# Kernel tuning notes

Hardware: AMD Instinct MI355X
Metric: run time of the kernel (lower is better)

## Reference

```python
"""One layer of a hybrid diffusion / flow-matching backbone, run for two request groups with shared weights.

Trunk layer (pre-RMSNorm, adaLN modulation, plain residual adds):
  h = RMSNorm(x) * (1 + scale1) + shift1
  x = x + gate1 * W_o( sigmoid(za) * GQA_attn(h) + sigmoid(zr) * HGRN2_bidir(h) )
  h = RMSNorm(x) * (1 + scale2) + shift2
  x = x + gate2 * ConvFFN(h)
with one combined input projection feeding both token mixers and both merge gates.
Context tokens are modulated by c_ctx and read only context; latent tokens are modulated by c,
attend in one softmax to all latent keys (2-D axial rotary) plus all cached context keys, and
start each HGRN2 direction scan from that direction's final context state.

Inputs:
  x_prompt   (BATCH, SEQ, D_MODEL)            context tokens of new requests
  x_sample   (DEC_BATCH, DEC_SEQ, D_MODEL)    noisy latent tokens (grid width GRID_W)
  c          (DEC_BATCH, D_MODEL)             conditioning vector of the denoising requests
  cache_k    (DEC_BATCH, DEPTH, PAST_LEN, N_KV_HEADS, HEAD_DIM)  normalised context keys
  cache_v    (DEC_BATCH, DEPTH, PAST_LEN, N_KV_HEADS, HEAD_DIM)  context values
  state_hgrn (DEC_BATCH, DEPTH, 2, R_HEADS, R_DK, R_DV)          final context HGRN2 state [fwd, bwd]
  c_ctx (D_MODEL,) and the layer weights.
Outputs (tuple):
  y_prompt       (BATCH, SEQ, D_MODEL)
  y_sample       (DEC_BATCH, DEC_SEQ, D_MODEL)
  new_cache_k    (BATCH, DEPTH, SEQ, N_KV_HEADS, HEAD_DIM)
  new_cache_v    (BATCH, DEPTH, SEQ, N_KV_HEADS, HEAD_DIM)
  new_state_hgrn (BATCH, DEPTH, 2, R_HEADS, R_DK, R_DV)
"""
import jax, jax.numpy as jnp
from jax import lax
import numpy as np

D_MODEL = 1024
BATCH = 16
SEQ = 256
DEPTH = 1
DEC_BATCH = 8
DEC_SEQ = 2048
PAST_LEN = 512

GRID_W = 64
HEAD_DIM = 64
N_HEADS = D_MODEL // HEAD_DIM
N_KV_HEADS = N_HEADS // 4
KV_GROUP = N_HEADS // N_KV_HEADS
ROPE_THETA = 10000.0
Q_BLOCK = 128
R_DK = 128
R_HEADS = D_MODEL // R_DK
R_DV = D_MODEL // R_HEADS
CHUNK = 64
D_FF = 2816
EPS = 1e-6
ATT_W = N_HEADS * HEAD_DIM
KV_W = N_KV_HEADS * HEAD_DIM
REC_K = R_HEADS * R_DK
REC_V = R_HEADS * R_DV
IN_WIDTHS = (ATT_W, KV_W, KV_W, REC_K, REC_K, REC_K, REC_V, REC_V, D_MODEL, D_MODEL)
IN_W = sum(IN_WIDTHS)
IN_SPLITS = tuple(int(s) for s in np.cumsum(IN_WIDTHS)[:-1])


def rmsnorm(x, gain):
    xf = x.astype(jnp.float32)
    y = xf * lax.rsqrt(jnp.mean(xf * xf, axis=-1, keepdims=True) + EPS)
    return (y * gain.astype(jnp.float32)).astype(x.dtype)


def axial_angles(n_tokens):
    rows = n_tokens // GRID_W
    row = jnp.repeat(jnp.arange(rows, dtype=jnp.float32), GRID_W)
    col = jnp.tile(jnp.arange(GRID_W, dtype=jnp.float32), rows)
    half = HEAD_DIM // 2
    inv_freq = 1.0 / (ROPE_THETA ** (jnp.arange(0, half, 2, dtype=jnp.float32) / half))
    return row[:, None] * inv_freq, col[:, None] * inv_freq


def _rotate(xa, ang):
    x1, x2 = jnp.split(xa, 2, axis=-1)
    cos = jnp.cos(ang)[None, :, None, :]
    sin = jnp.sin(ang)[None, :, None, :]
    return jnp.concatenate([x1 * cos - x2 * sin, x1 * sin + x2 * cos], axis=-1)


def apply_axial_rope(x, ang_row, ang_col):
    xf = x.astype(jnp.float32)
    half = HEAD_DIM // 2
    return jnp.concatenate([_rotate(xf[..., :half], ang_row), _rotate(xf[..., half:], ang_col)], axis=-1).astype(x.dtype)


def block_attention(q, k, v):
    B, Lq = q.shape[0], q.shape[1]
    nb = Lq // Q_BLOCK
    qb = q.reshape(B, nb, Q_BLOCK, N_KV_HEADS, KV_GROUP, HEAD_DIM).transpose(1, 0, 2, 3, 4, 5)
    kf = k.astype(jnp.float32)
    vf = v.astype(jnp.float32)
    scale = HEAD_DIM ** -0.5

    def one_block(qblk):
        s = jnp.einsum("bqkgd,bskd->bkgqs", qblk.astype(jnp.float32), kf) * scale
        p = jax.nn.softmax(s, axis=-1)
        return jnp.einsum("bkgqs,bskd->bqkgd", p, vf)

    o = lax.map(one_block, qb)
    return o.transpose(1, 0, 2, 3, 4, 5).reshape(B, Lq, ATT_W).astype(q.dtype)


def chunk_recurrence(q, k, v, g, s0):
    B, L, H, _ = q.shape
    DV = v.shape[-1]
    nc = L // CHUNK

    def to_chunks(a):
        return a.reshape(B, nc, CHUNK, H, a.shape[-1]).transpose(1, 0, 3, 2, 4)

    causal = jnp.tril(jnp.ones((CHUNK, CHUNK), jnp.float32))

    def step(S, inp):
        qc, kc, vc, gc = inp
        b = jnp.cumsum(gc, axis=2)
        b_last = b[:, :, -1:, :]
        q_dec = qc * jnp.exp(b)
        k_dec = kc * jnp.exp(-b)
        scores = jnp.einsum("bhtk,bhsk->bhts", q_dec, k_dec) * causal
        o = jnp.einsum("bhts,bhsv->bhtv", scores, vc) + jnp.einsum("bhtk,bhkv->bhtv", q_dec, S)
        S_new = jnp.exp(b_last[:, :, 0, :])[..., None] * S + jnp.einsum("bhsk,bhsv->bhkv", kc * jnp.exp(b_last - b), vc)
        return S_new, o

    S_fin, o = lax.scan(step, s0.astype(jnp.float32), (to_chunks(q), to_chunks(k), to_chunks(v), to_chunks(g)))
    return o.transpose(1, 0, 3, 2, 4).reshape(B, L, H, DV), S_fin


def token_mixer(h, w_in, w_o, q_gain, k_gain, r_gain, lb, ang_row, ang_col, ctx_k, ctx_v, s0_fwd, s0_bwd):
    B, L, _ = h.shape
    f32 = jnp.float32
    aq, ak, av, rq, rf_fwd, rf_bwd, ri, rg, za, zr = jnp.split(h @ w_in, IN_SPLITS, axis=-1)
    q = rmsnorm(aq.reshape(B, L, N_HEADS, HEAD_DIM), q_gain)
    k = rmsnorm(ak.reshape(B, L, N_KV_HEADS, HEAD_DIM), k_gain)
    v = av.reshape(B, L, N_KV_HEADS, HEAD_DIM)
    if ctx_k is None:
        k_all, v_all = k, v
    else:
        q = apply_axial_rope(q, ang_row, ang_col)
        k = apply_axial_rope(k, ang_row, ang_col)
        k_all = jnp.concatenate([k, ctx_k.astype(k.dtype)], axis=1)
        v_all = jnp.concatenate([v, ctx_v.astype(v.dtype)], axis=1)
    attn = block_attention(q, k_all, v_all)
    rqf = jax.nn.silu(rq.astype(f32)).reshape(B, L, R_HEADS, R_DK) * (R_DK ** -0.5)
    rif = ri.astype(f32).reshape(B, L, R_HEADS, R_DV)

    def gates(zf, lb_d):
        f = lb_d + (1.0 - lb_d) * jax.nn.sigmoid(zf.astype(f32).reshape(B, L, R_HEADS, R_DK))
        return 1.0 - f, jnp.log(f)

    k_f, g_f = gates(rf_fwd, lb[0])
    k_b, g_b = gates(rf_bwd, lb[1])
    if s0_fwd is None:
        s0_fwd = jnp.zeros((B, R_HEADS, R_DK, R_DV), f32)
        s0_bwd = jnp.zeros((B, R_HEADS, R_DK, R_DV), f32)
    o_f, S_f = chunk_recurrence(rqf, k_f, rif, g_f, s0_fwd)
    o_b, S_b = chunk_recurrence(rqf[:, ::-1], k_b[:, ::-1], rif[:, ::-1], g_b[:, ::-1], s0_bwd)
    o_rec = rmsnorm(o_f + o_b[:, ::-1], r_gain) * jax.nn.silu(rg.astype(f32)).reshape(B, L, R_HEADS, R_DV)
    rec = o_rec.reshape(B, L, REC_V).astype(h.dtype)
    merged = jax.nn.sigmoid(za) * attn + jax.nn.sigmoid(zr) * rec
    return merged @ w_o, k, v, S_f, S_b


def conv_ffn(h, w_up, conv_w, conv_b, w_down):
    u = h @ w_up
    up = jnp.pad(u, ((0, 0), (1, 1), (0, 0)))
    u = up[:, :-2] * conv_w[0] + up[:, 1:-1] * conv_w[1] + up[:, 2:] * conv_w[2] + conv_b
    a, b = jnp.split(u, 2, axis=-1)
    return (jax.nn.silu(a) * b) @ w_down


def adaln(cond, w, b):
    mod = (jax.nn.silu(cond) @ w + b).reshape(cond.shape[0], 6, D_MODEL)
    return tuple(mod[:, i][:, None, :] for i in range(6))


def setup_inputs(seed: int = 0) -> dict:
    key = jax.random.key(seed)
    ks = jax.random.split(key, 24)
    d = D_MODEL

    def nrm(k, shape, s):
        return jax.random.normal(k, shape, jnp.float32) * s

    return {
        "x_prompt": nrm(ks[0], (BATCH, SEQ, d), 1.0),
        "x_sample": nrm(ks[1], (DEC_BATCH, DEC_SEQ, d), 1.0),
        "c": nrm(ks[2], (DEC_BATCH, d), 1.0),
        "cache_k": nrm(ks[3], (DEC_BATCH, DEPTH, PAST_LEN, N_KV_HEADS, HEAD_DIM), 1.0),
        "cache_v": nrm(ks[4], (DEC_BATCH, DEPTH, PAST_LEN, N_KV_HEADS, HEAD_DIM), 1.0),
        "state_hgrn": nrm(ks[5], (DEC_BATCH, DEPTH, 2, R_HEADS, R_DK, R_DV), 0.5),
        "c_ctx": nrm(ks[6], (d,), 1.0),
        "ada_w": nrm(ks[7], (DEPTH, d, 6 * d), 0.5 * d ** -0.5),
        "ada_b": nrm(ks[8], (DEPTH, 6 * d), 0.02),
        "norm1": 1.0 + nrm(ks[9], (DEPTH, d), 0.02),
        "norm2": 1.0 + nrm(ks[10], (DEPTH, d), 0.02),
        "w_in": nrm(ks[11], (DEPTH, d, IN_W), d ** -0.5),
        "q_norm": 1.0 + nrm(ks[12], (DEPTH, HEAD_DIM), 0.02),
        "k_norm": 1.0 + nrm(ks[13], (DEPTH, HEAD_DIM), 0.02),
        "hgrn_lb_logits": nrm(ks[14], (2, DEPTH + 1, REC_K), 0.1),
        "hgrn_norm": 1.0 + nrm(ks[15], (DEPTH, R_DV), 0.02),
        "w_o": nrm(ks[16], (DEPTH, d, d), d ** -0.5),
        "w_up": nrm(ks[17], (DEPTH, d, 2 * D_FF), d ** -0.5),
        "conv_w": nrm(ks[18], (DEPTH, 3, 2 * D_FF), 3 ** -0.5),
        "conv_b": nrm(ks[19], (DEPTH, 2 * D_FF), 0.02),
        "w_down": nrm(ks[20], (DEPTH, D_FF, d), D_FF ** -0.5),
        "final_norm": 1.0 + nrm(ks[21], (d,), 0.02),
    }


def reference(x_prompt, x_sample, c, cache_k, cache_v, state_hgrn, c_ctx, ada_w, ada_b, norm1, norm2,
              w_in, q_norm, k_norm, hgrn_lb_logits, hgrn_norm, w_o, w_up, conv_w, conv_b, w_down, final_norm):
    lb_all = jnp.cumsum(jax.nn.softmax(hgrn_lb_logits.astype(jnp.float32), axis=1), axis=1)
    ang_row, ang_col = axial_angles(x_sample.shape[1])
    xp, xs = x_prompt, x_sample
    new_k, new_v, new_s = [], [], []
    for l in range(DEPTH):
        lb = lb_all[:, l].reshape(2, R_HEADS, R_DK)
        sh1, sc1, g1, sh2, sc2, g2 = adaln(c_ctx[None, :], ada_w[l], ada_b[l])
        h = rmsnorm(xp, norm1[l]) * (1.0 + sc1) + sh1
        out, k_c, v_c, s_f, s_b = token_mixer(h, w_in[l], w_o[l], q_norm[l], k_norm[l], hgrn_norm[l], lb,
                                              None, None, None, None, None, None)
        xp = xp + g1 * out
        h = rmsnorm(xp, norm2[l]) * (1.0 + sc2) + sh2
        xp = xp + g2 * conv_ffn(h, w_up[l], conv_w[l], conv_b[l], w_down[l])
        new_k.append(k_c)
        new_v.append(v_c)
        new_s.append(jnp.stack([s_f, s_b], axis=1).astype(xp.dtype))
        sh1, sc1, g1, sh2, sc2, g2 = adaln(c, ada_w[l], ada_b[l])
        h = rmsnorm(xs, norm1[l]) * (1.0 + sc1) + sh1
        out, _, _, _, _ = token_mixer(h, w_in[l], w_o[l], q_norm[l], k_norm[l], hgrn_norm[l], lb,
                                      ang_row, ang_col, cache_k[:, l], cache_v[:, l],
                                      state_hgrn[:, l, 0], state_hgrn[:, l, 1])
        xs = xs + g1 * out
        h = rmsnorm(xs, norm2[l]) * (1.0 + sc2) + sh2
        xs = xs + g2 * conv_ffn(h, w_up[l], conv_w[l], conv_b[l], w_down[l])
    y_prompt = rmsnorm(xp, final_norm)
    y_sample = rmsnorm(xs, final_norm)
    new_cache_k = jnp.stack(new_k, axis=1)
    new_cache_v = jnp.stack(new_v, axis=1)
    new_state_hgrn = jnp.stack(new_s, axis=1)
    return (y_prompt, y_sample, new_cache_k, new_cache_v, new_state_hgrn)
```

## Files before the change

### kernel.hip

```cpp
#include <hip/hip_runtime.h>
#include <hip/hip_cooperative_groups.h>
#include <hip/hip_bf16.h>
#include <cstdio>
#include <cstdint>
#include <cmath>
namespace cg = cooperative_groups;

constexpr int DM = 1024, NPR = 4096  , MTOT = 20480, MH = 10240  ;
constexpr int INW = 8704, DFF = 2816, UPW = 5632;
constexpr int KVP = 256;
constexpr float EPS = 1e-6f;
constexpr float QSCALE = 0.125f * 1.4426950408889634f;

#define GAS __attribute__((address_space(1)))
#define LAS __attribute__((address_space(3)))
typedef unsigned short bf16_t;
typedef float f32x2 __attribute__((ext_vector_type(2)));
typedef unsigned u32x2 __attribute__((ext_vector_type(2)));
typedef float f32x16 __attribute__((ext_vector_type(16)));

__device__ __forceinline__ float bf2f(unsigned short h) { return __uint_as_float(((unsigned)h) << 16); }
__device__ __forceinline__ float bflo(unsigned w) { return __uint_as_float(w << 16); }
__device__ __forceinline__ float bfhi(unsigned w) { return __uint_as_float(w & 0xffff0000u); }
__device__ __forceinline__ float fsigmoid(float x) { return __builtin_amdgcn_rcpf(1.0f + __expf(-x)); }
// ... 198 lines not shown
#pragma unroll
        for (int ai = 0; ai < 2; ++ai)
#pragma unroll
            for (int m = 0; m < 4; ++m) { const int r = ai * HALF + wr * 64 + m * 16 + fr; const unsigned off = (unsigned)(r * DM + col0); float ss = 0.f;
#pragma unroll
                for (int bj = 0; bj < 2; ++bj)
#pragma unroll
                    for (int n = 0; n < 2; ++n) { const f32x4 b = *(const f32x4*)(base + off + 32 * bj + 16 * n); const f32x4 gt = *(const f32x4*)(gp + 32 * bj + 16 * n); const f32x4 gg = *(const f32x4*)(gm + 32 * bj + 16 * n);
                        const f32x4 x1 = b + gt * acc[ai][bj][m][n];
                        *(f32x4*)(ob + off + 32 * bj + 16 * n) = x1; *(u32x2*)(hb + off + 32 * bj + 16 * n) = pk4(x1 * gg);
                        ss += (x1[0] * x1[0] + x1[1] * x1[1]) + (x1[2] * x1[2] + x1[3] * x1[3]); }
                ss += __shfl_xor(ss, 16); ss += __shfl_xor(ss, 32);
                if (fq == 0) atomicAdd(rs + r, ss);
                EPI_FENCE(); }
    }
};

struct EpiUp {
    static constexpr bool PERM = false, AFTER_DRAIN = false;
    bf16_t* O; int ldc; const float* rowss; const float* shw; int hf;
    __device__ __forceinline__ void operator()(const f32x4 (&acc)[2][2][4][2], const Unit& u, int wr, int wc, int fr, int fq) const {
        const int grow0 = hf * MH + u.pm * BM; const int mi = mod_of_row(grow0);
        bf16_t* base = O + (size_t)(u.pm * BM) * ldc + u.pn * BM + wc * 64; const float* sp = shw + mi * UPW + u.pn * BM + wc * 64 + 4 * fq; const float* rs = rowss + grow0;
#pragma unroll
        for (int ai = 0; ai < 2; ++ai)
#pragma unroll
            for (int m = 0; m < 4; ++m) { const int r = ai * HALF + wr * 64 + m * 16 + fr; bf16_t* rp = base + (unsigned)(r * ldc + 4 * fq);
                const float rstd = __builtin_amdgcn_rsqf(rs[r] * (1.0f / 1024.0f) + EPS);
#pragma unroll
                for (int bj = 0; bj < 2; ++bj)
#pragma unroll
                    for (int n = 0; n < 2; ++n) *(u32x2*)(rp + 32 * bj + 16 * n) = pk4(acc[ai][bj][m][n] * rstd + *(const f32x4*)(sp + 32 * bj + 16 * n));
                EPI_FENCE(); }
    }
};

struct EpiPlain {
    static constexpr bool PERM = false, AFTER_DRAIN = false;
    bf16_t* O; int ldc;
    __device__ __forceinline__ void operator()(const f32x4 (&acc)[2][2][4][2], const Unit& u, int wr, int wc, int fr, int fq) const {
        bf16_t* base = O + u.pn * BM + wc * 64 + 4 * fq;
#pragma unroll
        for (int ai = 0; ai < 2; ++ai)
#pragma unroll
            for (int m = 0; m < 4; ++m) { bf16_t* rp = base + (size_t)(u.pm * BM + ai * HALF + wr * 64 + m * 16 + fr) * ldc;
#pragma unroll
                for (int bj = 0; bj < 2; ++bj)
#pragma unroll
                    for (int n = 0; n < 2; ++n) *(u32x2*)(rp + 32 * bj + 16 * n) = pk4(acc[ai][bj][m][n]); }
    }
};

template <class Epi, class Sched, bool ALIGN_EPI = false, bool SP2 = false>
__device__ __forceinline__ void gemm_phase(PG8_LAS unsigned char* lds, const Gemm g, const Sched& S, const Epi& E) {
    int tid_o = threadIdx.x; asm volatile("" : "+v"(tid_o));
    const int tid = tid_o, wid = __builtin_amdgcn_readfirstlane(tid >> 6), lane = tid & 63, wr = wid >> 2, wc = wid & 3, fr = lane & 15, fq = lane >> 4;
    const int K = g.K, nt = K / BK;
    unsigned voffA[2], voffB[2];
#pragma unroll
    for (int i = 0; i < 2; ++i) { int R, C; stage_rc(tid * 16 + i * 8192, R, C); const int Rb = Epi::PERM ? ((R & ~31) + perm32(R & 31)) : R;
        voffA[i] = (unsigned)(R * K + C) * 2u; voffB[i] = (unsigned)(Rb * K + C) * 2u; }
    const size_t kstep = (size_t)(BK * 2);
    const size_t hstep = (size_t)HALF * K * 2;
    const size_t tstep = 2 * hstep;
    const unsigned ldsw = (unsigned)wid * 1024u;
    const int aoff = lds_byte(wr * 64 + fr, fq * 8), boff = lds_byte(wc * 32 + fr, fq * 8);
// ... 397 lines not shown
            asm volatile("s_waitcnt vmcnt(0)" ::: "memory");
        } else {
            XB_SPIN(xb_ld(&bar[XB_XGEN(b.x)]) == gen, bar);
            __builtin_amdgcn_fence(__ATOMIC_ACQUIRE, "agent");
            asm volatile("s_waitcnt vmcnt(0)" ::: "memory");
        }
    }
    __syncthreads();
}

struct Args { const float* in[22]; float* out; unsigned char* ws; int ph_lo, ph_hi; };

__device__ __forceinline__ void p0_transpose_item(const float* W, int K, int N, bf16_t* WT, int prow0, int lc0, LAS float* scr, int kb, int lane) {
    const int k0 = 64 * kb;
#pragma unroll 8
    for (int i = 0; i < 32; ++i) { const int kk = 2 * i + (lane >> 5); scr[kk * 33 + (lane & 31)] = W[(size_t)(k0 + kk) * N + lc0 + (lane & 31)]; }
    LDS_WAIT(); asm volatile("" ::: "memory");
    const int c = lane & 7;
#pragma unroll
    for (int j = 0; j < 4; ++j) { const int n = (lane >> 3) + 8 * j; const LAS float* s = scr + (8 * c) * 33 + n;
        v4u o; o.x = pk2(s[0 * 33], s[1 * 33]); o.y = pk2(s[2 * 33], s[3 * 33]); o.z = pk2(s[4 * 33], s[5 * 33]); o.w = pk2(s[6 * 33], s[7 * 33]);
        *(v4u*)(WT + (size_t)(prow0 + n) * K + k0 + 8 * c) = o; }
    LDS_WAIT(); asm volatile("" ::: "memory");
}

__device__ __forceinline__ void p0_prep(const __attribute__((address_space(4))) Args* a, LAS unsigned char* lds, int gw, int NGW, int wave, int lane, bool skip_ada = false) {
    LAS float* scr = (LAS float*)(lds + wave * 16384);
    unsigned char* ws = a->ws;
    const float* w_in = a->in[11]; const float* w_o = a->in[16]; const float* w_up = a->in[17]; const float* w_dn = a->in[20];
    constexpr int I_IN = 16 * 272, I_O = 16 * 32, I_UP = 16 * 176, I_DN = 44 * 32, I_T = I_IN + I_O + I_UP + I_DN, I_ADA = 96 * 16, I_ROPE = 16, I_LB = 32;
    for (int it = gw; it < I_T + I_ADA + I_ROPE + I_LB; it += NGW) {
        int r = it;
        if (r < I_T) {
            const float* W; int K, N, kb, pg; bf16_t* WT; bool isin = false;
            if (r < I_IN) { W = w_in; K = 1024; N = INW; kb = r / 272; pg = r % 272; WT = (bf16_t*)(ws + WS_WIN); isin = true; }
            else if ((r -= I_IN) < I_O) { W = w_o; K = 1024; N = 1024; kb = r / 32; pg = r % 32; WT = (bf16_t*)(ws + WS_WO); }
            else if ((r -= I_O) < I_UP) { W = w_up; K = 1024; N = UPW; kb = r / 176; pg = r % 176; WT = (bf16_t*)(ws + WS_WUP); }
            else { r -= I_UP; W = w_dn; K = DFF; N = 1024; kb = r / 32; pg = r % 32; WT = (bf16_t*)(ws + WS_WDN); }
            const int T = pg >> 3, g = pg & 7, bj = g >> 2, wc = g & 3;
            int lc0 = T * 256 + wc * 64 + bj * 32;
            if (isin && T >= 22) lc0 = (T < 26) ? 6656 + (T - 22) * 256 + wc * 64 + bj * 32 : (bj ? 7680 : 5632) + (T - 26) * 128 + wc * 32;
            p0_transpose_item(W, K, N, WT, pg * 32, lc0, scr, kb, lane);
        } else if ((r -= I_T) < I_ADA) {
            if (skip_ada) continue;
            const int g = r >> 4, kc = r & 15, n0 = g * 64 + lane, k0 = kc * 64;
            const float* c_in = a->in[2]; const float* cctx = a->in[6]; const float* adaw = a->in[7];
#pragma unroll
            for (int i = 0; i < 9; ++i) { const float cv = (i == 0) ? cctx[k0 + lane] : c_in[(i - 1) * 1024 + k0 + lane]; scr[lane * 12 + i] = fsilu(cv); }
            LDS_WAIT(); asm volatile("" ::: "memory");
            float acc[9];
#pragma unroll
            for (int i = 0; i < 9; ++i) acc[i] = 0.f;
#pragma unroll 8
            for (int kk = 0; kk < 64; ++kk) { const float w = adaw[(size_t)(k0 + kk) * 6144 + n0];
                const pg8::f32x4 s0 = *(const LAS pg8::f32x4*)(scr + kk * 12), s1 = *(const LAS pg8::f32x4*)(scr + kk * 12 + 4); const float s8 = scr[kk * 12 + 8];
                acc[0] += s0[0] * w; acc[1] += s0[1] * w; acc[2] += s0[2] * w; acc[3] += s0[3] * w; acc[4] += s1[0] * w; acc[5] += s1[1] * w; acc[6] += s1[2] * w; acc[7] += s1[3] * w; acc[8] += s8 * w; }
            float* mod = (float*)(ws + WS_MOD);
#pragma unroll
            for (int i = 0; i < 9; ++i) atomicAdd(mod + i * 6144 + n0, acc[i]);
            LDS_WAIT(); asm volatile("" ::: "memory");
        } else if ((r -= I_ADA) >= I_ROPE) {
            r -= I_ROPE; const int idx = r * 64 + lane, d = idx >> 10, cch = idx & 1023; const float* lg = a->in[14];
            ((float*)(ws + WS_LBT))[idx] = fsigmoid(lg[d * 2048 + cch] - lg[d * 2048 + 1024 + cch]);
        } else {
            const int idx = r * 64 + lane, pos = idx >> 4, i = idx & 15;
            const float invf = exp2f(-(float)i * 0.8304820237218406f); const float ang = (float)pos * invf;
            const float n = rintf(ang * 0.15915494309189535f); float rr = fmaf(-n, 6.2831854820251465f, ang); rr = fmaf(-n, -1.7484555e-7f, rr);
            float* rope = (float*)(ws + WS_ROPE); rope[idx * 2] = __cosf(rr); rope[idx * 2 + 1] = __sinf(rr);
        }
    }
}

template <int MODE> __device__ __forceinline__ void norm_row(const float* xrow, const float* gain, const float* mod, const float* adab, int shoff, int scoff, bf16_t* obf, float* of32, int lane) {
    const pg8::f32x4* xr = (const pg8::f32x4*)xrow + lane;
// ... 161 lines not shown
    KArgs ap = (KArgs)__builtin_amdgcn_kernarg_segment_ptr(); asm volatile("" : "+s"(ap)); unsigned char* const ws = ap->ws; float* const dout = ap->out; (void)ws; (void)dout;
#define AIN(i) (ap->in[i])
    const int lo = args.ph_lo, hi_ph = args.ph_hi;
    volatile LAS unsigned* bst = (volatile LAS unsigned*)(lds + RING_BYTES + 64);
    if (threadIdx.x < 2) bst[threadIdx.x] = 0u;
    __syncthreads();
    XcdBarrier xbar = xcd_barrier_post((unsigned*)(args.ws + WS_BAR), bst);
    cg::grid_group grid = cg::this_grid();
#ifndef PHMASK
#define PHMASK 0xFFFF
#endif
#define PEN(j) (((PHMASK) >> (j)) & 1)
#ifndef DUPMASK
#define DUPMASK 0
#endif
#define DUP(j) (((DUPMASK) >> (j)) & 1)
#define IN(k) (lo <= (k) && (k) < hi_ph)
#define SEAM(k) do { if (IN(k) && IN((k) + 1)) { if (lo < 0) grid.sync();     xcd_barrier(xbar); } } while (0)

    if (IN(0)) { PH_IDS(); p0_prep(ap, lds, gw, NGW, wave, lane); SEAM(0); }

    if (IN(1)) { PH_IDS(); const int hf = 0; const int rep_ = 0; (void)hf; (void)rep_;

            const float* adab = AIN(8); const float* mod = WSF(WS_MOD);
            do_norm1(ap, 0, gw, NGW, lane, true, true);
            if (hf == 0) { float* modb = WSF(WS_MODB); for (int i = gw * 64 + lane; i < 9 * 6144; i += NGW * 64) modb[i] = mod[i] + adab[i % 6144];
                float* gam = WSF(WS_GAM); const float* n2 = AIN(10); for (int i = gw * 64 + lane; i < 9 * 1024; i += NGW * 64) { const int b = i >> 10, cc = i & 1023; gam[i] = n2[cc] * (1.0f + mod[b * 6144 + 4096 + cc] + adab[4096 + cc]); }
                float* shw = WSF(WS_SHW); const bf16_t* WUP = WSB(WS_WUP);
                for (int p = gw; p < UPW; p += NGW) {
                    const v4u w0 = *(const v4u*)(WUP + (size_t)p * DM + 16 * lane), w1 = *(const v4u*)(WUP + (size_t)p * DM + 16 * lane + 8);
                    float wv[16];
#pragma unroll
                    for (int q = 0; q < 4; ++q) { wv[2 * q] = bflo(w0[q]); wv[2 * q + 1] = bfhi(w0[q]); wv[8 + 2 * q] = bflo(w1[q]); wv[8 + 2 * q + 1] = bfhi(w1[q]); }
                    const int T = p >> 8, pl = p & 255, lc = T * 256 + ((pl >> 5) & 3) * 64 + (pl >> 7) * 32 + (pl & 31);
#pragma unroll 1
                    for (int b = 0; b < 9; ++b) { float s = 0.f;
#pragma unroll
                        for (int q = 0; q < 4; ++q) { const pg8::f32x4 a = *(const pg8::f32x4*)(mod + b * 6144 + 3072 + 16 * lane + 4 * q) + *(const pg8::f32x4*)(adab + 3072 + 16 * lane + 4 * q);
                            s += a[0] * wv[4 * q] + a[1] * wv[4 * q + 1] + a[2] * wv[4 * q + 2] + a[3] * wv[4 * q + 3]; }
                        s = wave_sum(s); if (lane == 0) shw[b * UPW + lc] = s; }
                }
            }
            SEAM(1);
    }
    if (IN(2)) { PH_IDS(); const int hf = 0; const int rep_ = 0; (void)hf; (void)rep_;

            pg8::Gemm g{h1_buf(ws, dout, hf), WSB(WS_WIN), MH, INW, DM}; pg8::StaticOrder S; S.init(MH, INW, G, bx);
            float* nck = dout + (size_t)MTOT * DM; float* ncv = nck + (size_t)NPR * KVP;
            pg8::EpiInProj E{WSB(WS_Q), WSB(WS_K), WSB(WS_V), WSB(WS_RQ), WSB(WS_GF), WSB(WS_GB), WSB(WS_RI), WSB(WS_ZA), WSB(WS_PP), nck, ncv, AIN(12), AIN(13), WSF(WS_LBT), WSF(WS_ROPE), hf};
            pg8::gemm_phase<pg8::EpiInProj, pg8::StaticOrder, true, true>(lds, g, S, E);
            { const int rem = ((MH / 256) * (INW / 256)) % G;
              if (bx >= rem) do_norm1(ap, 1, (bx - rem) * NWAVES + wave, (G - rem) * NWAVES, lane, true, false); }
            SEAM(2);
    }
    if (IN(3)) { PH_IDS(); const int hf = 0; const int rep_ = 0; (void)hf; (void)rep_;

            const int nlong = hf ? 80 : 48, nbig = hf ? 640 : 384, nshort = hf ? 0 : 256, nsmall = hf ? 0 : 256;
#ifndef DUPREC
#define DUPREC 0
#endif
#ifndef DUPATT
#define DUPATT 0
#endif
            const int ndl = DUPREC ? nlong : 0, nda = DUPATT ? nbig : 0;
            const int ntot = ndl + nda + nlong + nbig + nshort + nsmall;
            LAS int* slot = (LAS int*)(lds + RING_BYTES); unsigned* ctl = (unsigned*)(ws + WS_CTL);
            bf16_t* Qb = WSB(WS_Q); bf16_t* Kb = WSB(WS_K); bf16_t* Vb = WSB(WS_V); bf16_t* RQ = WSB(WS_RQ); bf16_t* GF = WSB(WS_GF); bf16_t* GB = WSB(WS_GB); bf16_t* RI = WSB(WS_RI);
            float* nst = dout + (size_t)MTOT * DM + 2 * (size_t)NPR * KVP;
            for (;;) {
                __syncthreads();
                if (tid == 0) *slot = (int)atomicAdd(ctl + 64 * hf + ((DUP(2) && rep_ == 0) ? 16 : 0), 1u);
                __syncthreads();
                int it = *slot;
// ... 114 lines not shown
            const float* hg = AIN(15); bf16_t* Qb = WSB(WS_Q); bf16_t* ZA = WSB(WS_ZA); bf16_t* GF = WSB(WS_GF); bf16_t* GB = WSB(WS_GB); bf16_t* PP = WSB(WS_PP); bf16_t* H = WSB(WS_H);
            for (int r = gw; r < MH; r += NGW) {
                const size_t off = (size_t)r * DM + 16 * lane;
                v4u o[2], z[2], f[2], bq[2], p[2];
#pragma unroll
                for (int e = 0; e < 2; ++e) { o[e] = *(const v4u*)(Qb + off + 8 * e); z[e] = *(const v4u*)(ZA + off + 8 * e); f[e] = *(const v4u*)(GF + off + 8 * e); bq[e] = *(const v4u*)(GB + off + 8 * e); p[e] = *(const v4u*)(PP + off + 8 * e); }
                float s[16]; float ss = 0.f;
#pragma unroll
                for (int e = 0; e < 2; ++e)
#pragma unroll
                    for (int q = 0; q < 4; ++q) { s[8 * e + 2 * q] = bflo(f[e][q]) + bflo(bq[e][q]); s[8 * e + 2 * q + 1] = bfhi(f[e][q]) + bfhi(bq[e][q]); }
#pragma unroll
                for (int q = 0; q < 16; ++q) ss += s[q] * s[q];
                ss += __shfl_xor(ss, 1); ss += __shfl_xor(ss, 2); ss += __shfl_xor(ss, 4);
                const float rs = __builtin_amdgcn_rsqf(ss * (1.0f / 128.0f) + EPS);
                const int gc = (16 * lane) & 127;
                v4u outw[2];
#pragma unroll
                for (int e = 0; e < 2; ++e)
#pragma unroll
                    for (int q = 0; q < 4; ++q) {
                        const int i0 = 8 * e + 2 * q;
                        const float m0 = bflo(o[e][q]) * bflo(z[e][q]) + bflo(p[e][q]) * (s[i0] * rs * hg[gc + i0]);
                        const float m1 = bfhi(o[e][q]) * bfhi(z[e][q]) + bfhi(p[e][q]) * (s[i0 + 1] * rs * hg[gc + i0 + 1]);
                        outw[e][q] = pk2(m0, m1);
                    }
                *(v4u*)(H + off) = outw[0]; *(v4u*)(H + off + 8) = outw[1];
            }
            SEAM(7);
    }
    if (IN(8)) { PH_IDS(); const int hf = 0; const int rep_ = 0; (void)hf; (void)rep_;

            pg8::Gemm g{WSB(WS_H2), WSB(WS_WUP), MH, UPW, DM}; pg8::StaticOrder S; S.init(MH, UPW, G, bx);
            pg8::EpiUp E{WSB(WS_U), UPW, WSF(WS_ROWSS), WSF(WS_SHW), hf};
            pg8::gemm_phase<pg8::EpiUp, pg8::StaticOrder, true, true>(lds, g, S, E);
            SEAM(8);
    }
    if (IN(9)) { PH_IDS(); const int hf = 0; const int rep_ = 0; (void)hf; (void)rep_;

            const float* cw = AIN(18); const float* cb = AIN(19); const bf16_t* U = WSB(WS_U); bf16_t* ACT = WSB(WS_ACT);
            for (int item = gw; item < (MH / 16) * 11; item += NGW) {
                const int run = item / 11, st = item - run * 11, r0 = run * 16, grow0 = hf * MH + r0;
                const int t0 = grow0 < NPR ? (grow0 & 255) : ((grow0 - NPR) & 2047); const int Ls = grow0 < NPR ? 256 : 2048;
                const int c = (st * 64 + lane) * 4;
                const pg8::f32x4 wa0 = *(const pg8::f32x4*)(cw + c), wa1 = *(const pg8::f32x4*)(cw + UPW + c), wa2 = *(const pg8::f32x4*)(cw + 2 * UPW + c), ba = *(const pg8::f32x4*)(cb + c);
                const pg8::f32x4 wb0 = *(const pg8::f32x4*)(cw + DFF + c), wb1 = *(const pg8::f32x4*)(cw + UPW + DFF + c), wb2 = *(const pg8::f32x4*)(cw + 2 * UPW + DFF + c), bb = *(const pg8::f32x4*)(cb + DFF + c);
                const bf16_t* up = U + (size_t)r0 * UPW + c;
                u32x2 pa = {0u, 0u}, pb2 = {0u, 0u};
                if (t0 > 0) { pa = *(const u32x2*)(up - UPW); pb2 = *(const u32x2*)(up - UPW + DFF); }
                u32x2 ca = *(const u32x2*)(up), cb2 = *(const u32x2*)(up + DFF);
#pragma unroll
                for (int i = 0; i < 16; ++i) {
                    u32x2 na = {0u, 0u}, nb = {0u, 0u};
                    if (t0 + i < Ls - 1) { na = *(const u32x2*)(up + (size_t)(i + 1) * UPW); nb = *(const u32x2*)(up + (size_t)(i + 1) * UPW + DFF); }
                    pg8::f32x4 a, b;
                    a[0] = wa0[0] * bflo(pa.x) + wa1[0] * bflo(ca.x) + wa2[0] * bflo(na.x) + ba[0]; a[1] = wa0[1] * bfhi(pa.x) + wa1[1] * bfhi(ca.x) + wa2[1] * bfhi(na.x) + ba[1];
                    a[2] = wa0[2] * bflo(pa.y) + wa1[2] * bflo(ca.y) + wa2[2] * bflo(na.y) + ba[2]; a[3] = wa0[3] * bfhi(pa.y) + wa1[3] * bfhi(ca.y) + wa2[3] * bfhi(na.y) + ba[3];
                    b[0] = wb0[0] * bflo(pb2.x) + wb1[0] * bflo(cb2.x) + wb2[0] * bflo(nb.x) + bb[0]; b[1] = wb0[1] * bfhi(pb2.x) + wb1[1] * bfhi(cb2.x) + wb2[1] * bfhi(nb.x) + bb[1];
                    b[2] = wb0[2] * bflo(pb2.y) + wb1[2] * bflo(cb2.y) + wb2[2] * bflo(nb.y) + bb[2]; b[3] = wb0[3] * bfhi(pb2.y) + wb1[3] * bfhi(cb2.y) + wb2[3] * bfhi(nb.y) + bb[3];
                    u32x2 wv; wv.x = pk2(fsilu(a[0]) * b[0], fsilu(a[1]) * b[1]); wv.y = pk2(fsilu(a[2]) * b[2], fsilu(a[3]) * b[3]);
                    *(u32x2*)(ACT + (size_t)(r0 + i) * DFF + c) = wv;
                    pa = ca; pb2 = cb2; ca = na; cb2 = nb;
                }
            }
            SEAM(9);
    }
    if (IN(10)) { PH_IDS(); const int hf = 0; (void)hf;
            const int nun = (MH / 256) * (DM / 256); const int first = nun < G ? nun : 0;
            if (first == 0 || bx < first) {

            pg8::Gemm g{WSB(WS_ACT), WSB(WS_WDN), MH, DM, DFF}; pg8::StaticOrder S; S.init(MH, DM, G, bx);
            pg8::EpiResid E{dout, dout + (size_t)NPR * DM, dout, WSF(WS_MODB), 5120, hf};
            pg8::gemm_phase<pg8::EpiResid, pg8::StaticOrder, true, true>(lds, g, S, E);
            }
            if (bx >= first) {
            { pg8::Gemm g{WSB(WS_H), WSB(WS_WO), MH, DM, DM}; pg8::StaticOrder S; S.init(MH, DM, G - first, bx - first);
              pg8::EpiResidW E{AIN(0), AIN(1), dout, WSF(WS_MODB), WSF(WS_GAM), WSB(WS_H2), WSF(WS_ROWSS), 2048, 1};
              pg8::gemm_phase<pg8::EpiResidW, pg8::StaticOrder, true, true>(lds, g, S, E); }
            }
            SEAM(10);
    }
    if (IN(11)) { PH_IDS(); const int hf = 1; const int rep_ = 0; (void)hf; (void)rep_;

            pg8::Gemm g{WSB(WS_H2), WSB(WS_WUP), MH, UPW, DM}; pg8::StaticOrder S; S.init(MH, UPW, G, bx);
            pg8::EpiUp E{WSB(WS_U), UPW, WSF(WS_ROWSS), WSF(WS_SHW), hf};
            pg8::gemm_phase<pg8::EpiUp, pg8::StaticOrder, true, true>(lds, g, S, E);
            { const int rem = ((MH / 256) * (UPW / 256)) % G; if (bx >= rem) do_final(ap, 0, (bx - rem) * NWAVES + wave, (G - rem) * NWAVES, lane); }
            SEAM(11);
    }
    if (IN(12)) { PH_IDS(); const int hf = 1; const int rep_ = 0; (void)hf; (void)rep_;

            const float* cw = AIN(18); const float* cb = AIN(19); const bf16_t* U = WSB(WS_U); bf16_t* ACT = WSB(WS_ACT);
            for (int item = gw; item < (MH / 16) * 11; item += NGW) {
                const int run = item / 11, st = item - run * 11, r0 = run * 16, grow0 = hf * MH + r0;
                const int t0 = grow0 < NPR ? (grow0 & 255) : ((grow0 - NPR) & 2047); const int Ls = grow0 < NPR ? 256 : 2048;
                const int c = (st * 64 + lane) * 4;
                const pg8::f32x4 wa0 = *(const pg8::f32x4*)(cw + c), wa1 = *(const pg8::f32x4*)(cw + UPW + c), wa2 = *(const pg8::f32x4*)(cw + 2 * UPW + c), ba = *(const pg8::f32x4*)(cb + c);
                const pg8::f32x4 wb0 = *(const pg8::f32x4*)(cw + DFF + c), wb1 = *(const pg8::f32x4*)(cw + UPW + DFF + c), wb2 = *(const pg8::f32x4*)(cw + 2 * UPW + DFF + c), bb = *(const pg8::f32x4*)(cb + DFF + c);
                const bf16_t* up = U + (size_t)r0 * UPW + c;
                u32x2 pa = {0u, 0u}, pb2 = {0u, 0u};
                if (t0 > 0) { pa = *(const u32x2*)(up - UPW); pb2 = *(const u32x2*)(up - UPW + DFF); }
                u32x2 ca = *(const u32x2*)(up), cb2 = *(const u32x2*)(up + DFF);
#pragma unroll
                for (int i = 0; i < 16; ++i) {
                    u32x2 na = {0u, 0u}, nb = {0u, 0u};
                    if (t0 + i < Ls - 1) { na = *(const u32x2*)(up + (size_t)(i + 1) * UPW); nb = *(const u32x2*)(up + (size_t)(i + 1) * UPW + DFF); }
                    pg8::f32x4 a, b;
                    a[0] = wa0[0] * bflo(pa.x) + wa1[0] * bflo(ca.x) + wa2[0] * bflo(na.x) + ba[0]; a[1] = wa0[1] * bfhi(pa.x) + wa1[1] * bfhi(ca.x) + wa2[1] * bfhi(na.x) + ba[1];
                    a[2] = wa0[2] * bflo(pa.y) + wa1[2] * bflo(ca.y) + wa2[2] * bflo(na.y) + ba[2]; a[3] = wa0[3] * bfhi(pa.y) + wa1[3] * bfhi(ca.y) + wa2[3] * bfhi(na.y) + ba[3];
                    b[0] = wb0[0] * bflo(pb2.x) + wb1[0] * bflo(cb2.x) + wb2[0] * bflo(nb.x) + bb[0]; b[1] = wb0[1] * bfhi(pb2.x) + wb1[1] * bfhi(cb2.x) + wb2[1] * bfhi(nb.x) + bb[1];
                    b[2] = wb0[2] * bflo(pb2.y) + wb1[2] * bflo(cb2.y) + wb2[2] * bflo(nb.y) + bb[2]; b[3] = wb0[3] * bfhi(pb2.y) + wb1[3] * bfhi(cb2.y) + wb2[3] * bfhi(nb.y) + bb[3];
                    u32x2 wv; wv.x = pk2(fsilu(a[0]) * b[0], fsilu(a[1]) * b[1]); wv.y = pk2(fsilu(a[2]) * b[2], fsilu(a[3]) * b[3]);
                    *(u32x2*)(ACT + (size_t)(r0 + i) * DFF + c) = wv;
                    pa = ca; pb2 = cb2; ca = na; cb2 = nb;
                }
            }
            SEAM(12);
    }
    if (IN(13)) { PH_IDS(); const int hf = 1; const int rep_ = 0; (void)hf; (void)rep_;

            pg8::Gemm g{WSB(WS_ACT), WSB(WS_WDN), MH, DM, DFF}; pg8::StaticOrder S; S.init(MH, DM, G, bx);
            pg8::EpiResid E{dout, dout + (size_t)NPR * DM, dout, WSF(WS_MODB), 5120, hf};
            pg8::gemm_phase<pg8::EpiResid, pg8::StaticOrder, true, true>(lds, g, S, E);
            SEAM(13);
    }
    if (IN(14)) { PH_IDS(); do_final(ap, 1, gw, NGW, lane); }
#undef IN
#undef SEAM
}

extern "C" void kernel_launch(void* const* d_in, const int* in_sizes, int n_in, void* d_out, int out_size, void* d_ws, size_t ws_size, hipStream_t stream) {
    static int grid = 0;
    if (grid == 0) {
        if (n_in != 22 || ws_size < WS_END) { fprintf(stderr, "kernel_launch: unexpected n_in %d / ws_size %zu\n", n_in, ws_size); grid = -1; return; }
        int dev = 0, cus = 0, per_cu = 0;
        hipGetDevice(&dev); hipDeviceGetAttribute(&cus, hipDeviceAttributeMultiprocessorCount, dev);
        if (hipFuncSetAttribute((const void*)fwd_mega, hipFuncAttributeMaxDynamicSharedMemorySize, LDS_BYTES) != hipSuccess) { fprintf(stderr, "kernel_launch: hipFuncSetAttribute failed\n"); grid = -1; return; }
        if (hipOccupancyMaxActiveBlocksPerMultiprocessor(&per_cu, (const void*)fwd_mega, NTHR, LDS_BYTES) != hipSuccess || per_cu < 1) { fprintf(stderr, "kernel_launch: occupancy query says %d\n", per_cu); per_cu = 1; }
        (void)hipGetLastError();
        grid = cus;
    }
    if (grid < 0) return;
    hipMemsetAsync((char*)d_ws + WS_CTL, 0, CTL_ZERO_BYTES, stream);
    Args a{};
    for (int i = 0; i < 22; ++i) a.in[i] = (const float*)d_in[i];
    a.out = (float*)d_out; a.ws = (unsigned char*)d_ws;
#if MK_SINGLE
    a.ph_lo = 0; a.ph_hi = N_PHASES;
// ... 8 lines not shown
```

Before: 1.571 ms.

## Fuse depthwise conv and SwiGLU gating into the up-projection GEMM epilogue

```diff
diff --git a/kernel.hip b/kernel.hip
--- a/kernel.hip
+++ b/kernel.hip
@@ -254,6 +254,57 @@
 #pragma unroll
                     for (int n = 0; n < 2; ++n) *(u32x2*)(rp + 32 * bj + 16 * n) = pk4(acc[ai][bj][m][n] * rstd + *(const f32x4*)(sp + 32 * bj + 16 * n));
                 EPI_FENCE(); }
+    }
+};
+
+__device__ __forceinline__ float dpp_prev(float cur, float prevblk) {
+    const int x = __builtin_amdgcn_update_dpp(0, __float_as_int(prevblk), 0x121, 0xf, 0xf, true);
+    return __int_as_float(__builtin_amdgcn_update_dpp(x, __float_as_int(cur), 0x111, 0xf, 0xf, false)); }
+__device__ __forceinline__ float dpp_next(float cur, float nextblk) {
+    const int x = __builtin_amdgcn_update_dpp(0, __float_as_int(nextblk), 0x12F, 0xf, 0xf, true);
+    return __int_as_float(__builtin_amdgcn_update_dpp(x, __float_as_int(cur), 0x101, 0xf, 0xf, false)); }
+struct EpiUpAct {
+    static constexpr bool PERM = false, AFTER_DRAIN = false;
+    bf16_t* ACT; bf16_t* EB; const float* rowss; const float* shw; const float* cw; const float* cb; int hf;
+    __device__ __forceinline__ void operator()(f32x4 (&acc)[2][2][4][2], const Unit& u, int wr, int wc, int fr, int fq) const {
+        const int grow0 = hf * MH + u.pm * BM; const int mi = mod_of_row(grow0); const int T = u.pn;
+        const float* sp = shw + mi * UPW + T * 256 + wc * 32 + 4 * fq; const float* rs = rowss + grow0;
+#pragma unroll
+        for (int ai = 0; ai < 2; ++ai)
+#pragma unroll
+            for (int m = 0; m < 4; ++m) { const float rstd = __builtin_amdgcn_rsqf(rs[ai * HALF + wr * 64 + m * 16 + fr] * (1.0f / 1024.0f) + EPS);
+#pragma unroll
+                for (int bj = 0; bj < 2; ++bj)
+#pragma unroll
+                    for (int n = 0; n < 2; ++n) acc[ai][bj][m][n] = acc[ai][bj][m][n] * rstd + *(const f32x4*)(sp + 128 * bj + 16 * n); }
+        EPI_FENCE();
+#pragma unroll
+        for (int n = 0; n < 2; ++n) {
+            const int ch = T * 128 + wc * 32 + 16 * n + 4 * fq;
+            const f32x4 wa0 = *(const f32x4*)(cw + ch), wa1 = *(const f32x4*)(cw + UPW + ch), wa2 = *(const f32x4*)(cw + 2 * UPW + ch), ba = *(const f32x4*)(cb + ch);
+            const f32x4 wb0 = *(const f32x4*)(cw + DFF + ch), wb1 = *(const f32x4*)(cw + UPW + DFF + ch), wb2 = *(const f32x4*)(cw + 2 * UPW + DFF + ch), bb = *(const f32x4*)(cb + DFF + ch);
+#pragma unroll
+            for (int ai = 0; ai < 2; ++ai)
+#pragma unroll
+                for (int m = 0; m < 4; ++m) {
+                    const int mp = m > 0 ? m - 1 : m, mn = m < 3 ? m + 1 : m;
+                    const f32x4 ua = acc[ai][0][m][n], ub = acc[ai][1][m][n];
+                    f32x4 o;
+#pragma unroll
+                    for (int j = 0; j < 4; ++j) {
+                        const float pa = dpp_prev(ua[j], acc[ai][0][mp][n][j]), na = dpp_next(ua[j], acc[ai][0][mn][n][j]);
+                        const float pb = dpp_prev(ub[j], acc[ai][1][mp][n][j]), nb = dpp_next(ub[j], acc[ai][1][mn][n][j]);
+                        const float ca = wa0[j] * pa + wa1[j] * ua[j] + wa2[j] * na + ba[j];
+                        const float cbv = wb0[j] * pb + wb1[j] * ub[j] + wb2[j] * nb + bb[j];
+                        o[j] = fsilu(ca) * cbv;
+                    }
+                    const int r64 = m * 16 + fr; const int lrow = u.pm * BM + ai * HALF + wr * 64 + r64;
+                    if (r64 != 0 && r64 != 63) *(u32x2*)(ACT + (unsigned)(lrow * DFF + ch)) = pk4(o);
+                    if (r64 < 2 || r64 > 61) { const int e = r64 < 2 ? r64 : r64 - 60; const unsigned eo = (unsigned)((((lrow >> 6) * 4 + e) * 2) * DFF + ch);
+                        *(u32x2*)(EB + eo) = pk4(ua); *(u32x2*)(EB + eo + DFF) = pk4(ub); }
+                    EPI_FENCE();
+                }
+        }
     }
 };
 
@@ -717,14 +768,15 @@
     for (int it = gw; it < I_T + I_ADA + I_ROPE + I_LB; it += NGW) {
         int r = it;
         if (r < I_T) {
-            const float* W; int K, N, kb, pg; bf16_t* WT; bool isin = false;
+            const float* W; int K, N, kb, pg; bf16_t* WT; bool isin = false, isup = false;
             if (r < I_IN) { W = w_in; K = 1024; N = INW; kb = r / 272; pg = r % 272; WT = (bf16_t*)(ws + WS_WIN); isin = true; }
             else if ((r -= I_IN) < I_O) { W = w_o; K = 1024; N = 1024; kb = r / 32; pg = r % 32; WT = (bf16_t*)(ws + WS_WO); }
-            else if ((r -= I_O) < I_UP) { W = w_up; K = 1024; N = UPW; kb = r / 176; pg = r % 176; WT = (bf16_t*)(ws + WS_WUP); }
+            else if ((r -= I_O) < I_UP) { W = w_up; K = 1024; N = UPW; kb = r / 176; pg = r % 176; WT = (bf16_t*)(ws + WS_WUP); isup = true; }
             else { r -= I_UP; W = w_dn; K = DFF; N = 1024; kb = r / 32; pg = r % 32; WT = (bf16_t*)(ws + WS_WDN); }
             const int T = pg >> 3, g = pg & 7, bj = g >> 2, wc = g & 3;
             int lc0 = T * 256 + wc * 64 + bj * 32;
             if (isin && T >= 22) lc0 = (T < 26) ? 6656 + (T - 22) * 256 + wc * 64 + bj * 32 : (bj ? 7680 : 5632) + (T - 26) * 128 + wc * 32;
+            if (isup) lc0 = (bj ? DFF : 0) + T * 128 + wc * 32;
             p0_transpose_item(W, K, N, WT, pg * 32, lc0, scr, kb, lane);
         } else if ((r -= I_T) < I_ADA) {
             if (skip_ada) continue;
@@ -952,13 +1004,12 @@
                     float wv[16];
 #pragma unroll
                     for (int q = 0; q < 4; ++q) { wv[2 * q] = bflo(w0[q]); wv[2 * q + 1] = bfhi(w0[q]); wv[8 + 2 * q] = bflo(w1[q]); wv[8 + 2 * q + 1] = bfhi(w1[q]); }
-                    const int T = p >> 8, pl = p & 255, lc = T * 256 + ((pl >> 5) & 3) * 64 + (pl >> 7) * 32 + (pl & 31);
-#pragma unroll 1
+                    #pragma unroll 1
                     for (int b = 0; b < 9; ++b) { float s = 0.f;
 #pragma unroll
                         for (int q = 0; q < 4; ++q) { const pg8::f32x4 a = *(const pg8::f32x4*)(mod + b * 6144 + 3072 + 16 * lane + 4 * q) + *(const pg8::f32x4*)(adab + 3072 + 16 * lane + 4 * q);
                             s += a[0] * wv[4 * q] + a[1] * wv[4 * q + 1] + a[2] * wv[4 * q + 2] + a[3] * wv[4 * q + 3]; }
-                        s = wave_sum(s); if (lane == 0) shw[b * UPW + lc] = s; }
+                        s = wave_sum(s); if (lane == 0) shw[b * UPW + p] = s; }
                 }
             }
             SEAM(1);
@@ -1139,36 +1190,35 @@
     if (IN(8)) { PH_IDS(); const int hf = 0; const int rep_ = 0; (void)hf; (void)rep_;
 
             pg8::Gemm g{WSB(WS_H2), WSB(WS_WUP), MH, UPW, DM}; pg8::StaticOrder S; S.init(MH, UPW, G, bx);
-            pg8::EpiUp E{WSB(WS_U), UPW, WSF(WS_ROWSS), WSF(WS_SHW), hf};
-            pg8::gemm_phase<pg8::EpiUp, pg8::StaticOrder, true, true>(lds, g, S, E);
+            pg8::EpiUpAct E{WSB(WS_ACT), WSB(WS_U), WSF(WS_ROWSS), WSF(WS_SHW), AIN(18), AIN(19), hf};
+            pg8::gemm_phase<pg8::EpiUpAct, pg8::StaticOrder, true, true>(lds, g, S, E);
             SEAM(8);
     }
     if (IN(9)) { PH_IDS(); const int hf = 0; const int rep_ = 0; (void)hf; (void)rep_;
 
-            const float* cw = AIN(18); const float* cb = AIN(19); const bf16_t* U = WSB(WS_U); bf16_t* ACT = WSB(WS_ACT);
-            for (int item = gw; item < (MH / 16) * 11; item += NGW) {
-                const int run = item / 11, st = item - run * 11, r0 = run * 16, grow0 = hf * MH + r0;
-                const int t0 = grow0 < NPR ? (grow0 & 255) : ((grow0 - NPR) & 2047); const int Ls = grow0 < NPR ? 256 : 2048;
+            const float* cw = AIN(18); const float* cb = AIN(19); const bf16_t* EB = WSB(WS_U); bf16_t* ACT = WSB(WS_ACT);
+            for (int item = gw; item < (MH / 64) * 2 * 11; item += NGW) {
+                const int st = item % 11, re = item / 11, blk = re >> 1, last = re & 1;
+                const int lrow = blk * 64 + (last ? 63 : 0), grow = hf * MH + lrow;
+                const int t = grow < NPR ? (grow & 255) : ((grow - NPR) & 2047); const int Ls = grow < NPR ? 256 : 2048;
                 const int c = (st * 64 + lane) * 4;
+                const bool hp = last || t > 0, hn = !last || t < Ls - 1;
+                const bf16_t* ecur = EB + (ptrdiff_t)((blk * 4 + (last ? 3 : 0)) * 2) * DFF + c;
+                const bf16_t* eprev = EB + (ptrdiff_t)((last ? blk * 4 + 2 : (blk - 1) * 4 + 3) * 2) * DFF + c;
+                const bf16_t* enext = EB + (ptrdiff_t)((last ? (blk + 1) * 4 : blk * 4 + 1) * 2) * DFF + c;
+                u32x2 pa = {0u, 0u}, pb2 = {0u, 0u}, na = {0u, 0u}, nb = {0u, 0u};
+                const u32x2 ca = *(const u32x2*)ecur, cb2 = *(const u32x2*)(ecur + DFF);
+                if (hp) { pa = *(const u32x2*)eprev; pb2 = *(const u32x2*)(eprev + DFF); }
+                if (hn) { na = *(const u32x2*)enext; nb = *(const u32x2*)(enext + DFF); }
                 const pg8::f32x4 wa0 = *(const pg8::f32x4*)(cw + c), wa1 = *(const pg8::f32x4*)(cw + UPW + c), wa2 = *(const pg8::f32x4*)(cw + 2 * UPW + c), ba = *(const pg8::f32x4*)(cb + c);
                 const pg8::f32x4 wb0 = *(const pg8::f32x4*)(cw + DFF + c), wb1 = *(const pg8::f32x4*)(cw + UPW + DFF + c), wb2 = *(const pg8::f32x4*)(cw + 2 * UPW + DFF + c), bb = *(const pg8::f32x4*)(cb + DFF + c);
-                const bf16_t* up = U + (size_t)r0 * UPW + c;
-                u32x2 pa = {0u, 0u}, pb2 = {0u, 0u};
-                if (t0 > 0) { pa = *(const u32x2*)(up - UPW); pb2 = *(const u32x2*)(up - UPW + DFF); }
-                u32x2 ca = *(const u32x2*)(up), cb2 = *(const u32x2*)(up + DFF);
-#pragma unroll
-                for (int i = 0; i < 16; ++i) {
-                    u32x2 na = {0u, 0u}, nb = {0u, 0u};
-                    if (t0 + i < Ls - 1) { na = *(const u32x2*)(up + (size_t)(i + 1) * UPW); nb = *(const u32x2*)(up + (size_t)(i + 1) * UPW + DFF); }
-                    pg8::f32x4 a, b;
-                    a[0] = wa0[0] * bflo(pa.x) + wa1[0] * bflo(ca.x) + wa2[0] * bflo(na.x) + ba[0]; a[1] = wa0[1] * bfhi(pa.x) + wa1[1] * bfhi(ca.x) + wa2[1] * bfhi(na.x) + ba[1];
-                    a[2] = wa0[2] * bflo(pa.y) + wa1[2] * bflo(ca.y) + wa2[2] * bflo(na.y) + ba[2]; a[3] = wa0[3] * bfhi(pa.y) + wa1[3] * bfhi(ca.y) + wa2[3] * bfhi(na.y) + ba[3];
-                    b[0] = wb0[0] * bflo(pb2.x) + wb1[0] * bflo(cb2.x) + wb2[0] * bflo(nb.x) + bb[0]; b[1] = wb0[1] * bfhi(pb2.x) + wb1[1] * bfhi(cb2.x) + wb2[1] * bfhi(nb.x) + bb[1];
-                    b[2] = wb0[2] * bflo(pb2.y) + wb1[2] * bflo(cb2.y) + wb2[2] * bflo(nb.y) + bb[2]; b[3] = wb0[3] * bfhi(pb2.y) + wb1[3] * bfhi(cb2.y) + wb2[3] * bfhi(nb.y) + bb[3];
-                    u32x2 wv; wv.x = pk2(fsilu(a[0]) * b[0], fsilu(a[1]) * b[1]); wv.y = pk2(fsilu(a[2]) * b[2], fsilu(a[3]) * b[3]);
-                    *(u32x2*)(ACT + (size_t)(r0 + i) * DFF + c) = wv;
-                    pa = ca; pb2 = cb2; ca = na; cb2 = nb;
-                }
+                pg8::f32x4 a, b;
+                a[0] = wa0[0] * bflo(pa.x) + wa1[0] * bflo(ca.x) + wa2[0] * bflo(na.x) + ba[0]; a[1] = wa0[1] * bfhi(pa.x) + wa1[1] * bfhi(ca.x) + wa2[1] * bfhi(na.x) + ba[1];
+                a[2] = wa0[2] * bflo(pa.y) + wa1[2] * bflo(ca.y) + wa2[2] * bflo(na.y) + ba[2]; a[3] = wa0[3] * bfhi(pa.y) + wa1[3] * bfhi(ca.y) + wa2[3] * bfhi(na.y) + ba[3];
+                b[0] = wb0[0] * bflo(pb2.x) + wb1[0] * bflo(cb2.x) + wb2[0] * bflo(nb.x) + bb[0]; b[1] = wb0[1] * bfhi(pb2.x) + wb1[1] * bfhi(cb2.x) + wb2[1] * bfhi(nb.x) + bb[1];
+                b[2] = wb0[2] * bflo(pb2.y) + wb1[2] * bflo(cb2.y) + wb2[2] * bflo(nb.y) + bb[2]; b[3] = wb0[3] * bfhi(pb2.y) + wb1[3] * bfhi(cb2.y) + wb2[3] * bfhi(nb.y) + bb[3];
+                u32x2 wv; wv.x = pk2(fsilu(a[0]) * b[0], fsilu(a[1]) * b[1]); wv.y = pk2(fsilu(a[2]) * b[2], fsilu(a[3]) * b[3]);
+                *(u32x2*)(ACT + (size_t)lrow * DFF + c) = wv;
             }
             SEAM(9);
     }
@@ -1190,37 +1240,36 @@
     if (IN(11)) { PH_IDS(); const int hf = 1; const int rep_ = 0; (void)hf; (void)rep_;
 
             pg8::Gemm g{WSB(WS_H2), WSB(WS_WUP), MH, UPW, DM}; pg8::StaticOrder S; S.init(MH, UPW, G, bx);
-            pg8::EpiUp E{WSB(WS_U), UPW, WSF(WS_ROWSS), WSF(WS_SHW), hf};
-            pg8::gemm_phase<pg8::EpiUp, pg8::StaticOrder, true, true>(lds, g, S, E);
+            pg8::EpiUpAct E{WSB(WS_ACT), WSB(WS_U), WSF(WS_ROWSS), WSF(WS_SHW), AIN(18), AIN(19), hf};
+            pg8::gemm_phase<pg8::EpiUpAct, pg8::StaticOrder, true, true>(lds, g, S, E);
             { const int rem = ((MH / 256) * (UPW / 256)) % G; if (bx >= rem) do_final(ap, 0, (bx - rem) * NWAVES + wave, (G - rem) * NWAVES, lane); }
             SEAM(11);
     }
     if (IN(12)) { PH_IDS(); const int hf = 1; const int rep_ = 0; (void)hf; (void)rep_;
 
-            const float* cw = AIN(18); const float* cb = AIN(19); const bf16_t* U = WSB(WS_U); bf16_t* ACT = WSB(WS_ACT);
-            for (int item = gw; item < (MH / 16) * 11; item += NGW) {
-                const int run = item / 11, st = item - run * 11, r0 = run * 16, grow0 = hf * MH + r0;
-                const int t0 = grow0 < NPR ? (grow0 & 255) : ((grow0 - NPR) & 2047); const int Ls = grow0 < NPR ? 256 : 2048;
+            const float* cw = AIN(18); const float* cb = AIN(19); const bf16_t* EB = WSB(WS_U); bf16_t* ACT = WSB(WS_ACT);
+            for (int item = gw; item < (MH / 64) * 2 * 11; item += NGW) {
+                const int st = item % 11, re = item / 11, blk = re >> 1, last = re & 1;
+                const int lrow = blk * 64 + (last ? 63 : 0), grow = hf * MH + lrow;
+                const int t = grow < NPR ? (grow & 255) : ((grow - NPR) & 2047); const int Ls = grow < NPR ? 256 : 2048;
                 const int c = (st * 64 + lane) * 4;
+                const bool hp = last || t > 0, hn = !last || t < Ls - 1;
+                const bf16_t* ecur = EB + (ptrdiff_t)((blk * 4 + (last ? 3 : 0)) * 2) * DFF + c;
+                const bf16_t* eprev = EB + (ptrdiff_t)((last ? blk * 4 + 2 : (blk - 1) * 4 + 3) * 2) * DFF + c;
+                const bf16_t* enext = EB + (ptrdiff_t)((last ? (blk + 1) * 4 : blk * 4 + 1) * 2) * DFF + c;
+                u32x2 pa = {0u, 0u}, pb2 = {0u, 0u}, na = {0u, 0u}, nb = {0u, 0u};
+                const u32x2 ca = *(const u32x2*)ecur, cb2 = *(const u32x2*)(ecur + DFF);
+                if (hp) { pa = *(const u32x2*)eprev; pb2 = *(const u32x2*)(eprev + DFF); }
+                if (hn) { na = *(const u32x2*)enext; nb = *(const u32x2*)(enext + DFF); }
                 const pg8::f32x4 wa0 = *(const pg8::f32x4*)(cw + c), wa1 = *(const pg8::f32x4*)(cw + UPW + c), wa2 = *(const pg8::f32x4*)(cw + 2 * UPW + c), ba = *(const pg8::f32x4*)(cb + c);
                 const pg8::f32x4 wb0 = *(const pg8::f32x4*)(cw + DFF + c), wb1 = *(const pg8::f32x4*)(cw + UPW + DFF + c), wb2 = *(const pg8::f32x4*)(cw + 2 * UPW + DFF + c), bb = *(const pg8::f32x4*)(cb + DFF + c);
-                const bf16_t* up = U + (size_t)r0 * UPW + c;
-                u32x2 pa = {0u, 0u}, pb2 = {0u, 0u};
-                if (t0 > 0) { pa = *(const u32x2*)(up - UPW); pb2 = *(const u32x2*)(up - UPW + DFF); }
-                u32x2 ca = *(const u32x2*)(up), cb2 = *(const u32x2*)(up + DFF);
-#pragma unroll
-                for (int i = 0; i < 16; ++i) {
-                    u32x2 na = {0u, 0u}, nb = {0u, 0u};
-                    if (t0 + i < Ls - 1) { na = *(const u32x2*)(up + (size_t)(i + 1) * UPW); nb = *(const u32x2*)(up + (size_t)(i + 1) * UPW + DFF); }
-                    pg8::f32x4 a, b;
-                    a[0] = wa0[0] * bflo(pa.x) + wa1[0] * bflo(ca.x) + wa2[0] * bflo(na.x) + ba[0]; a[1] = wa0[1] * bfhi(pa.x) + wa1[1] * bfhi(ca.x) + wa2[1] * bfhi(na.x) + ba[1];
-                    a[2] = wa0[2] * bflo(pa.y) + wa1[2] * bflo(ca.y) + wa2[2] * bflo(na.y) + ba[2]; a[3] = wa0[3] * bfhi(pa.y) + wa1[3] * bfhi(ca.y) + wa2[3] * bfhi(na.y) + ba[3];
-                    b[0] = wb0[0] * bflo(pb2.x) + wb1[0] * bflo(cb2.x) + wb2[0] * bflo(nb.x) + bb[0]; b[1] = wb0[1] * bfhi(pb2.x) + wb1[1] * bfhi(cb2.x) + wb2[1] * bfhi(nb.x) + bb[1];
-                    b[2] = wb0[2] * bflo(pb2.y) + wb1[2] * bflo(cb2.y) + wb2[2] * bflo(nb.y) + bb[2]; b[3] = wb0[3] * bfhi(pb2.y) + wb1[3] * bfhi(cb2.y) + wb2[3] * bfhi(nb.y) + bb[3];
-                    u32x2 wv; wv.x = pk2(fsilu(a[0]) * b[0], fsilu(a[1]) * b[1]); wv.y = pk2(fsilu(a[2]) * b[2], fsilu(a[3]) * b[3]);
-                    *(u32x2*)(ACT + (size_t)(r0 + i) * DFF + c) = wv;
-                    pa = ca; pb2 = cb2; ca = na; cb2 = nb;
-                }
+                pg8::f32x4 a, b;
+                a[0] = wa0[0] * bflo(pa.x) + wa1[0] * bflo(ca.x) + wa2[0] * bflo(na.x) + ba[0]; a[1] = wa0[1] * bfhi(pa.x) + wa1[1] * bfhi(ca.x) + wa2[1] * bfhi(na.x) + ba[1];
+                a[2] = wa0[2] * bflo(pa.y) + wa1[2] * bflo(ca.y) + wa2[2] * bflo(na.y) + ba[2]; a[3] = wa0[3] * bfhi(pa.y) + wa1[3] * bfhi(ca.y) + wa2[3] * bfhi(na.y) + ba[3];
+                b[0] = wb0[0] * bflo(pb2.x) + wb1[0] * bflo(cb2.x) + wb2[0] * bflo(nb.x) + bb[0]; b[1] = wb0[1] * bfhi(pb2.x) + wb1[1] * bfhi(cb2.x) + wb2[1] * bfhi(nb.x) + bb[1];
+                b[2] = wb0[2] * bflo(pb2.y) + wb1[2] * bflo(cb2.y) + wb2[2] * bflo(nb.y) + bb[2]; b[3] = wb0[3] * bfhi(pb2.y) + wb1[3] * bfhi(cb2.y) + wb2[3] * bfhi(nb.y) + bb[3];
+                u32x2 wv; wv.x = pk2(fsilu(a[0]) * b[0], fsilu(a[1]) * b[1]); wv.y = pk2(fsilu(a[2]) * b[2], fsilu(a[3]) * b[3]);
+                *(u32x2*)(ACT + (size_t)lrow * DFF + c) = wv;
             }
             SEAM(12);
     }
```

New measurement: 1.464 ms. -6.8%, faster.
